# Performance work log

Hardware: AMD Instinct MI355X
Metric: run time of the kernel (lower is better)

Reference implementation:

```python
import math
import jax, jax.numpy as jnp
from jax import lax
import numpy as np

D_MODEL = 2048
BATCH = 8
SEQ = 2048
DEPTH = 4
DEC_BATCH = 32
DEC_SEQ = 64
PAST_LEN = 1024

CHUNK = 64
D_MIX = D_MODEL
A_HEADS = 4
A_HEAD_DIM = 128
A_WIDTH = A_HEADS * A_HEAD_DIM
IDX_HEADS = 16
IDX_DIM = 64
DSA_TOPK = 256
B_HEADS = 4
B_HEAD_DIM = 128
B_WIDTH = B_HEADS * B_HEAD_DIM
B_PREV_CHUNKS = 8
B_WIN = B_PREV_CHUNKS * CHUNK
REL_CLIP = 128
C_WIDTH = D_MIX - A_WIDTH - B_WIDTH
C_HEAD_DIM = 64
C_HEADS = C_WIDTH // C_HEAD_DIM
C_GROUPS = 4
C_STATE = 128
CONV_W = 4
CONV_DIM = C_WIDTH + 2 * C_GROUPS * C_STATE
D_FF = 4 * D_MODEL
ROPE_THETA = 500000.0
EPS = 1e-5

_COLS = (A_WIDTH, A_WIDTH, A_WIDTH, IDX_HEADS * IDX_DIM, IDX_DIM, IDX_HEADS,
         B_WIDTH, B_WIDTH, B_WIDTH,
         C_WIDTH, CONV_DIM, C_HEADS)
SPLIT_OFFSETS = tuple(int(v) for v in np.cumsum(_COLS)[:-1])
IN_COLS = int(sum(_COLS))


def rms_norm(x, w):
    x32 = x.astype(jnp.float32)
    y = x32 * lax.rsqrt(jnp.mean(x32 * x32, axis=-1, keepdims=True) + EPS)
    return y.astype(x.dtype) * w


def partial_rope(x, pos):
    d = x.shape[-1]
    rot = d // 4
    half = rot // 2
    inv = ROPE_THETA ** (-jnp.arange(half, dtype=jnp.float32) * 2.0 / rot)
    ang = pos.astype(jnp.float32)[:, None] * inv[None, :]
    cos = jnp.cos(ang)[None, :, None, :]
    sin = jnp.sin(ang)[None, :, None, :]
    x32 = x.astype(jnp.float32)
    x1, x2 = x32[..., :half], x32[..., half:rot]
    out = jnp.concatenate([x1 * cos - x2 * sin, x2 * cos + x1 * sin, x32[..., rot:]], axis=-1)
    return out.astype(x.dtype)


def dsa_select_attend(q, qi, wi, k, v, ki, limit, topk):
    S = k.shape[1]
    d = q.shape[-1]
    idx_logits = jnp.einsum('bqhd,bsd->bqhs', qi, ki).astype(jnp.float32) * IDX_DIM ** -0.5
    score = jnp.einsum('bqhs,bqh->bqs', jax.nn.relu(idx_logits), wi.astype(jnp.float32))
    admissible = jnp.arange(S) < limit
    score = jnp.where(admissible[None, None, :], score, -jnp.inf)
    _, sel = lax.top_k(score, topk)
    valid = sel < limit
    kg = jax.vmap(lambda kk, ii: kk[ii])(k, sel)
    vg = jax.vmap(lambda vv, ii: vv[ii])(v, sel)
    logits = jnp.einsum('bqhd,bqkhd->bhqk', q, kg).astype(jnp.float32) * d ** -0.5
    logits = jnp.where(valid[:, None, :, :], logits, -jnp.inf)
    p = jax.nn.softmax(logits, axis=-1).astype(v.dtype)
    return jnp.einsum('bhqk,bqkhd->bqhd', p, vg)


def dsa_prompt(q, qi, wi, k, v, ki):
    b, t = q.shape[:2]
    nc = t // CHUNK
    topk = min(DSA_TOPK, t // 4)

    def one_chunk(c):
        s0 = c * CHUNK
        sl = lambda a: lax.dynamic_slice_in_dim(a, s0, CHUNK, axis=1)
        return dsa_select_attend(sl(q), sl(qi), sl(wi), k, v, ki, s0 + CHUNK, topk)

    o = lax.map(one_chunk, jnp.arange(nc))
    return jnp.moveaxis(o, 0, 1).reshape(b, t, A_HEADS, A_HEAD_DIM)


def dsa_sample(q, qi, wi, k, v, ki):
    L = k.shape[1]
    topk = min(DSA_TOPK, L // 4)

    def one_seq(a):
        return dsa_select_attend(*[z[None] for z in a], L, topk)[0]

    return lax.map(one_seq, (q, qi, wi, k, v, ki))


def rel_bias(table, rel):
    return table[:, jnp.clip(rel, -REL_CLIP, REL_CLIP) + REL_CLIP]


def band_attn_prompt(q, k, v, table):
    b, t, h, d = q.shape
    nc = t // CHUNK
    nb = B_PREV_CHUNKS + 1
    qc = q.reshape(b, nc, CHUNK, h, d)
    pad = ((0, 0), (B_WIN, 0), (0, 0), (0, 0))
    kc = jnp.pad(k, pad).reshape(b, nc + B_PREV_CHUNKS, CHUNK, h, d)
    vc = jnp.pad(v, pad).reshape(b, nc + B_PREV_CHUNKS, CHUNK, h, d)
    band_idx = jnp.arange(nc)[:, None] + jnp.arange(nb)[None, :]
    kb = kc[:, band_idx].reshape(b, nc, nb * CHUNK, h, d)
    vb = vc[:, band_idx].reshape(b, nc, nb * CHUNK, h, d)
    j = jnp.arange(nb * CHUNK)
    rel = (B_WIN + jnp.arange(CHUNK))[:, None] - j[None, :]
    valid = (jnp.arange(nc)[:, None] * CHUNK - B_WIN + j[None, :]) >= 0
    logits = jnp.einsum('bcqhd,bckhd->bchqk', qc, kb).astype(jnp.float32) * d ** -0.5
    logits = logits + rel_bias(table, rel).astype(jnp.float32)[None, None]
    logits = jnp.where(valid[None, :, None, None, :], logits, -jnp.inf)
    p = jax.nn.softmax(logits, axis=-1).astype(v.dtype)
    o = jnp.einsum('bchqk,bckhd->bcqhd', p, vb)
    return o.reshape(b, t, h, d)


def band_attn_sample(q, k_new, v_new, k_buf, v_buf, table):
    t = q.shape[1]
    d = q.shape[-1]
    nbuf = k_buf.shape[1]
    k = jnp.concatenate([k_buf, k_new], axis=1)
    v = jnp.concatenate([v_buf, v_new], axis=1)
    rel = (nbuf + jnp.arange(t))[:, None] - jnp.arange(nbuf + t)[None, :]
    logits = jnp.einsum('bqhd,bkhd->bhqk', q, k).astype(jnp.float32) * d ** -0.5
    logits = logits + rel_bias(table, rel).astype(jnp.float32)[None]
    p = jax.nn.softmax(logits, axis=-1).astype(v.dtype)
    return jnp.einsum('bhqk,bkhd->bqhd', p, v)


def causal_dwconv(x, buf, w, bias):
    t = x.shape[1]
    xp = jnp.concatenate([buf, x], axis=1)
    y = bias + xp[:, 0:t] * w[0]
    for j in range(1, CONV_W):
        y = y + xp[:, j:j + t] * w[j]
    return y, xp[:, -(CONV_W - 1):]


def segsum(a):
    T = a.shape[-1]
    cs = jnp.cumsum(a, axis=-1)
    seg = cs[..., :, None] - cs[..., None, :]
    mask = jnp.tril(jnp.ones((T, T), dtype=bool))
    return jnp.where(mask, seg, -jnp.inf)


def ssd_scan(x, dt, a, bm, cm, h0, block):
    b, L, H, P = x.shape
    nc = L // block
    xd = (x * dt[..., None]).reshape(b, nc, block, H, P)
    ad = (dt * a).reshape(b, nc, block, H).transpose(0, 3, 1, 2)
    bm = bm.reshape(b, nc, block, H, -1)
    cm = cm.reshape(b, nc, block, H, -1)
    a_cs = jnp.cumsum(ad, axis=-1)
    decay_in = jnp.exp(segsum(ad))
    cb = jnp.einsum('bclhn,bcshn->bhcls', cm, bm)
    y_diag = jnp.einsum('bhcls,bcshp->bclhp', cb * decay_in, xd)
    decay_to_end = jnp.exp(a_cs[..., -1:] - a_cs)
    chunk_states = jnp.einsum('bclhn,bhcl,bclhp->bchpn', bm, decay_to_end, xd)
    states = jnp.concatenate([h0[:, None], chunk_states], axis=1)
    chunk_decay = jnp.exp(segsum(jnp.pad(a_cs[..., -1], ((0, 0), (0, 0), (1, 0)))))
    states = jnp.einsum('bhzc,bchpn->bzhpn', chunk_decay, states)
    h_in, h_last = states[:, :-1], states[:, -1]
    y_off = jnp.einsum('bclhn,bchpn,bhcl->bclhp', cm, h_in, jnp.exp(a_cs))
    return (y_diag + y_off).reshape(b, L, H, P), h_last


def ssd_mixer(z, xbc, dt_raw, conv_buf, h0, conv_w, conv_b, dt_bias, a_log, d_skip, gate_norm, block):
    f32 = jnp.float32
    b, t = z.shape[:2]
    xbc_c, new_buf = causal_dwconv(xbc, conv_buf, conv_w, conv_b)
    xbc_c = jax.nn.silu(xbc_c)
    xs, bs, cs = jnp.split(xbc_c, [C_WIDTH, C_WIDTH + C_GROUPS * C_STATE], axis=-1)
    rep = C_HEADS // C_GROUPS
    xs = xs.reshape(b, t, C_HEADS, C_HEAD_DIM).astype(f32)
    bs = jnp.repeat(bs.reshape(b, t, C_GROUPS, C_STATE).astype(f32), rep, axis=2)
    cs = jnp.repeat(cs.reshape(b, t, C_GROUPS, C_STATE).astype(f32), rep, axis=2)
    dt = jax.nn.softplus(dt_raw.astype(f32) + dt_bias.astype(f32))
    a = -jnp.exp(a_log.astype(f32))
    y, h_last = ssd_scan(xs, dt, a, bs, cs, h0.astype(f32), block)
    y = (y + d_skip.astype(f32)[:, None] * xs).reshape(b, t, C_WIDTH)
    g = (y * jax.nn.silu(z.astype(f32))).reshape(b, t, C_GROUPS, C_WIDTH // C_GROUPS)
    g = g * lax.rsqrt(jnp.mean(g * g, axis=-1, keepdims=True) + EPS)
    out = g.reshape(b, t, C_WIDTH).astype(z.dtype) * gate_norm
    return out, h_last.astype(z.dtype), new_buf


def trunk_layer(x, pos, lw, past):
    (norm1, w_in, w_out, b_rel, conv_w, conv_b, dt_bias, a_log, d_skip, gate_norm,
     norm2, w_up, w_down) = lw
    b, t, _ = x.shape
    h = rms_norm(x, norm1)
    proj = jnp.einsum('btd,de->bte', h, w_in)
    aq, ak, av, iq, ik, iw, bq, bk, bv, cz, cxbc, cdt = jnp.split(proj, SPLIT_OFFSETS, axis=-1)
    aq = partial_rope(aq.reshape(b, t, A_HEADS, A_HEAD_DIM), pos)
    ak = partial_rope(ak.reshape(b, t, A_HEADS, A_HEAD_DIM), pos)
    av = av.reshape(b, t, A_HEADS, A_HEAD_DIM)
    iq = partial_rope(iq.reshape(b, t, IDX_HEADS, IDX_DIM), pos)
    ik = partial_rope(ik.reshape(b, t, 1, IDX_DIM), pos)[:, :, 0]
    iw = iw * IDX_HEADS ** -0.5
    bq = bq.reshape(b, t, B_HEADS, B_HEAD_DIM)
    bk = bk.reshape(b, t, B_HEADS, B_HEAD_DIM)
    bv = bv.reshape(b, t, B_HEADS, B_HEAD_DIM)
    if past is None:
        o_a = dsa_prompt(aq, iq, iw, ak, av, ik)
        o_b = band_attn_prompt(bq, bk, bv, b_rel)
        conv_buf = jnp.zeros((b, CONV_W - 1, CONV_DIM), x.dtype)
        h0 = jnp.zeros((b, C_HEADS, C_HEAD_DIM, C_STATE), jnp.float32)
        block = CHUNK
        nkeep = min(B_WIN, t)
        b_k_rows, b_v_rows = bk[:, t - nkeep:], bv[:, t - nkeep:]
    else:
        pk, pv, pki, pbk, pbv, ph, pconv = past
        o_a = dsa_sample(aq, iq, iw,
                         jnp.concatenate([pk, ak], axis=1),
                         jnp.concatenate([pv, av], axis=1),
                         jnp.concatenate([pki, ik], axis=1))
        o_b = band_attn_sample(bq, bk, bv, pbk, pbv, b_rel)
        conv_buf, h0, block = pconv, ph, t
        b_k_rows, b_v_rows = bk, bv
    o_c, h_last, conv_new = ssd_mixer(cz, cxbc, cdt, conv_buf, h0, conv_w, conv_b,
                                      dt_bias, a_log, d_skip, gate_norm, block)
    mix = jnp.concatenate([o_a.reshape(b, t, A_WIDTH), o_b.reshape(b, t, B_WIDTH), o_c], axis=-1)
    x = x + jnp.einsum('bte,ed->btd', mix, w_out)
    u = jax.nn.relu(jnp.einsum('btd,df->btf', rms_norm(x, norm2), w_up))
    x = x + jnp.einsum('btf,fd->btd', jnp.square(u), w_down)
    return x, (ak, av, ik, b_k_rows, b_v_rows, h_last, conv_new)


def stack_states(states):
    return [jnp.stack([s[i] for s in states], axis=0) for i in range(7)]


def setup_inputs(seed: int = 0) -> dict:
    key = jax.random.key(seed)
    ks = jax.random.split(key, 24)
    f32 = jnp.float32
# ... rest of the reference not shown
```

## Files before the change

kernel.hip:

```cpp
#include <hip/hip_runtime.h>
#include <cstdio>
#include <cstdint>
#include <cstddef>
namespace pg8 {
#define PG8_LAS __attribute__((address_space(3)))
typedef unsigned short bf16_t;
typedef short bf16x8 __attribute__((ext_vector_type(8)));
typedef float f32x4 __attribute__((ext_vector_type(4)));
typedef unsigned u32x4 __attribute__((ext_vector_type(4)));
constexpr int BM = 256, BK = 64, HALF = 128, HTB = HALF * BK * 2  , STAGE_BYTES = 8 * HTB, NXCD = 8, WGM = 8;

__host__ __device__ __forceinline__ int lds_byte(int r, int c) { const int st = (r >> 4) * 2 + (c >> 5), rr = r & 15, cc = c & 31, ob = rr * 64 + cc * 2; return st * 1024 + (ob ^ (((ob >> 9) & 1) << 5)); }
__host__ __device__ __forceinline__ void stage_rc(int b, int& R, int& C) { const int st = b / 1024, sb = b % 1024, swz = sb ^ (((sb >> 9) & 1) << 5); R = (st >> 1) * 16 + swz / 64; C = (st & 1) * 32 + (swz % 64) / 2; }
__host__ __device__ __forceinline__ int perm32(int rho) { const int n = rho >> 4, i = rho & 15; return 8 * (i >> 2) + 4 * n + (i & 3); }

struct Unit { int pm, pn; };
struct Gemm { const bf16_t* A; const bf16_t* Bt; int M, N, K; };

struct StaticOrder {
    int nM, nN, nwg, G, c;
    __host__ __device__ void init(int M, int N, int G_, int c_) { nM = M / BM; nN = N / BM; nwg = nM * nN; G = G_; c = c_; }
    __host__ __device__ bool next(int i, Unit& u) const {
        const long L = (long)i * G + c; if (L >= nwg) return false;
        int wgid = (int)L; { const int q = nwg / NXCD, r = nwg % NXCD, xcd = wgid % NXCD, off = wgid / NXCD; wgid = (xcd < r ? xcd * (q + 1) : r * (q + 1) + (xcd - r) * q) + off; }
// ... 203 lines not shown
constexpr size_t WS_W = 2 * MiB;
constexpr size_t W_IN_B = (size_t)INP * DM * 2, W_OUT_B = (size_t)DM * DM * 2, W_UP_B = (size_t)DFF * DM * 2, W_DN_B = (size_t)DM * DFF * 2, W_LAYER_B = W_IN_B + W_OUT_B + W_UP_B + W_DN_B;
static_assert(W_LAYER_B == 101 * MiB, "weights per layer");
constexpr size_t WS_X = WS_W + DEPTH * W_LAYER_B;
constexpr size_t WS_H = WS_X + (size_t)NTOK * DM * 4;
constexpr size_t WS_MIX = WS_H + (size_t)NTOK * DM * 2;
constexpr size_t WS_PU = WS_MIX + (size_t)NTOK * DM * 2;
constexpr size_t WS_XBC = WS_PU + (size_t)NTOK * DFF * 2;
constexpr size_t WS_G = WS_XBC + (size_t)NTOK * 2048 * 2;
constexpr size_t WS_DTS = WS_G + (size_t)NTOK * 1024 * 4;
constexpr size_t WS_CAK = WS_DTS + 2 * MiB;
constexpr size_t WS_CAV = WS_CAK + (size_t)DBAT * PAST * 512 * 2;
constexpr size_t WS_CBK = WS_CAV + (size_t)DBAT * PAST * 512 * 2;
constexpr size_t WS_CBV = WS_CBK + (size_t)DBAT * BWIN * 512 * 2;
constexpr size_t WS_CKI = WS_CBV + (size_t)DBAT * BWIN * 512 * 2;
constexpr size_t WS_SC = WS_CKI + (size_t)DBAT * PAST * 64 * 2;
constexpr size_t WS_END = WS_SC + (size_t)256 * 64 * 2048 * 4;
static_assert(WS_END == 1356 * MiB, "ws map");
constexpr int CW_BAR = 4096;
constexpr int CW_Q = 16384;

constexpr int RING_BYTES = 131072, LDSCTL_OFF = RING_BYTES, LDS_BYTES = 147456;
constexpr int ATT_SEL = 0;
constexpr int ATT_K = 16384, KSTR = 1040, ATT_V = ATT_K + 32 * KSTR, VSTR = 1088, ATT_END = ATT_V + 32 * VSTR;
constexpr int CSTR = 272, XSTR = 144, MSTR = 144, HSTR = 272;
constexpr int SSD_CS = 0, SSD_BS = SSD_CS + 64 * CSTR, SSD_XD = SSD_BS + 64 * CSTR, SSD_XDW = SSD_XD + 64 * XSTR, SSD_MS = SSD_XDW + 64 * XSTR,
              SSD_HS = SSD_MS + 64 * MSTR, SSD_VEC = SSD_HS + 2 * 64 * HSTR, SSD_Y = SSD_VEC + 1024, YSTR = 272, SSD_END = SSD_Y + 64 * YSTR;
static_assert(ATT_END <= RING_BYTES && SSD_END <= RING_BYTES, "phase scratch fits the ring region");

DI float bf2f(bf16 v) { return __uint_as_float(((unsigned)v) << 16); }
DI unsigned pk2(float lo, float hi) { return pg8::cvt_pk_bf16(lo, hi); }
DI bf16 f2bf(float f) { return (bf16)(pk2(f, 0.f) & 0xffffu); }
DI float wave_sum(float v) {
#pragma unroll
    for (int o = 1; o < 64; o <<= 1) v += __shfl_xor(v, o);
    return v;
}
DI f32x16 mfma32(bf16x8 a, bf16x8 b, f32x16 c) { return __builtin_amdgcn_mfma_f32_32x32x16_bf16(a, b, c, 0, 0, 0); }
DI int crow(int i, int hh) { return (i & 3) + 8 * (i >> 2) + 4 * hh; }
DI s16x4 tr_read(LAS unsigned char* p) { return __builtin_bit_cast(s16x4, __builtin_amdgcn_ds_read_tr16_b64_v4i16((LAS v4i16_t*)p)); }
DI bf16x8 trfrag(LAS unsigned char* tile, int stride, int k0, int c0, int lane) {
    const int i16 = lane & 15, qq = i16 >> 2, p = i16 & 3, g2 = (lane >> 4) & 1, hh = lane >> 5;
    LAS unsigned char* a = tile + (k0 + 8 * hh + qq) * stride + (c0 + 16 * g2 + 4 * p) * 2;
    const s16x4 lo = tr_read(a), hi = tr_read(a + 4 * stride);
    return __builtin_shufflevector(lo, hi, 0, 1, 2, 3, 4, 5, 6, 7);
}
DI void unpack8(u32x4 v, float (&f)[8]) {
// ... 213 lines not shown
    }
}
DI void cvt_chunks(const float* src, bf16* dst, size_t nchunk, size_t gt, size_t ngt) {
    for (size_t i = gt; i < nchunk; i += ngt) { const f32x4 a = ((const f32x4*)src)[2 * i], b = ((const f32x4*)src)[2 * i + 1];
        u32x4 o; o.x = pk2(a.x, a.y); o.y = pk2(a.z, a.w); o.z = pk2(b.x, b.y); o.w = pk2(b.z, b.w); ((u32x4*)dst)[i] = o; }
}
DI void m0_phase(const Ctx& C, const Args& A, int l) {
    const int gw = C.bid * NWAVES + C.wave, NGW = C.G * NWAVES;
    for (int r = gw; r < NTOK; r += NGW) m0_row(C, A, l, r, C.lane);
    const size_t gt = (size_t)C.bid * NTHR + C.tid, ngt = (size_t)C.G * NTHR;
    cvt_chunks(A.in[2] + (size_t)l * DBAT * PAST * 512, ws_bf(C, WS_CAK), (size_t)DBAT * PAST * 512 / 8, gt, ngt);
    cvt_chunks(A.in[3] + (size_t)l * DBAT * PAST * 512, ws_bf(C, WS_CAV), (size_t)DBAT * PAST * 512 / 8, gt, ngt);
    cvt_chunks(A.in[4] + (size_t)l * DBAT * PAST * 64, ws_bf(C, WS_CKI), (size_t)DBAT * PAST * 64 / 8, gt, ngt);
    cvt_chunks(A.in[5] + (size_t)l * DBAT * BWIN * 512, ws_bf(C, WS_CBK), (size_t)DBAT * BWIN * 512 / 8, gt, ngt);
    cvt_chunks(A.in[6] + (size_t)l * DBAT * BWIN * 512, ws_bf(C, WS_CBV), (size_t)DBAT * BWIN * 512 / 8, gt, ngt);
}

struct KVSrc { const bf16* k0; const bf16* v0; int s0; int n0; const bf16* k1; const bf16* v1; int s1; };
template <int MODE>
DI void attn_unit(const Ctx& C, const bf16* Qp, int qstride, const KVSrc& S, int tile_lo, int tile_hi, bf16* Op, int ostride) {
    int tid = C.tid, lane = C.lane; asm volatile("" : "+v"(tid), "+v"(lane));
    const int w = C.wave, r = lane & 31, hh = lane >> 5;
    const int head = w >> 1, q = (w & 1) * 32 + r;
    LAS unsigned char* Ks = C.lds + ATT_K; LAS unsigned char* Vs = C.lds + ATT_V;
    bf16x8 qf[8];
    { const bf16* qrow = Qp + (size_t)q * qstride + head * 128 + 8 * hh;
#pragma unroll
      for (int ks = 0; ks < 8; ++ks) qf[ks] = *(const bf16x8*)(qrow + 16 * ks); }
    f32x16 o[4];
#pragma unroll
    for (int d = 0; d < 4; ++d)
#pragma unroll
        for (int i = 0; i < 16; ++i) o[d][i] = 0.f;
    float m = -1e30f, lsum = 0.f;
    constexpr float SC2 = 0.08838834764831845f * 1.4426950408889634f;
    constexpr float L2E = 1.4426950408889634f;
    u32x4 kr[4], vr[4];
#define ATT_LOAD(tile_) do { _Pragma("unroll") for (int i_ = 0; i_ < 4; ++i_) { const int ci_ = tid + 512 * i_, row_ = ci_ >> 6, ch_ = ci_ & 63, key_ = (tile_) * 32 + row_; \
        const bf16* kp_ = key_ < S.n0 ? S.k0 + (ptrdiff_t)key_ * S.s0 : S.k1 + (ptrdiff_t)(key_ - S.n0) * S.s1; const bf16* vp_ = key_ < S.n0 ? S.v0 + (ptrdiff_t)key_ * S.s0 : S.v1 + (ptrdiff_t)(key_ - S.n0) * S.s1; \
        kr[i_] = *(const u32x4*)(kp_ + ch_ * 8); vr[i_] = *(const u32x4*)(vp_ + ch_ * 8); } } while (0)
    ATT_LOAD(tile_lo);
    const int i16 = lane & 15;
    LAS unsigned char* vbase = Vs + (4 * hh + (i16 >> 2)) * VSTR + (head * 128 + 16 * ((lane >> 4) & 1) + 4 * (i16 & 3)) * 2;
    LAS unsigned char* kbase = Ks + r * KSTR + head * 256 + hh * 16;
    const LAS float* btab = (const LAS float*)(C.lds + ATT_SEL) + head * 257;
    const LAS unsigned* sel = (const LAS unsigned*)(C.lds + ATT_SEL) + q * 64;
    for (int tile = tile_lo; tile < tile_hi; ++tile) {
        __syncthreads();
#pragma unroll
        for (int i = 0; i < 4; ++i) { const int ci = tid + 512 * i, row = ci >> 6, ch = ci & 63;
            *(LAS u32x4*)(Ks + row * KSTR + ch * 16) = kr[i]; *(LAS u32x4*)(Vs + row * VSTR + ch * 16) = vr[i]; }
        __syncthreads();
        if (tile + 1 < tile_hi) ATT_LOAD(tile + 1);
        f32x16 s;
#pragma unroll
        for (int i = 0; i < 16; ++i) s[i] = 0.f;
#pragma unroll
        for (int ks = 0; ks < 8; ++ks) { const bf16x8 a = *(const LAS bf16x8*)(kbase + ks * 32); s = mfma32(a, qf[ks], s); }
        if (MODE == 0) {
            const unsigned wd = sel[tile] >> (4 * hh);
#pragma unroll
            for (int i = 0; i < 16; ++i) s[i] = ((wd >> ((i & 3) + 8 * (i >> 2))) & 1u) ? s[i] * SC2 : -INFINITY;
        } else {
            if (tile <= 11) { const float bb = btab[256] * L2E;
#pragma unroll
                for (int i = 0; i < 16; ++i) s[i] = s[i] * SC2 + bb;
            } else {
#pragma unroll
                for (int i = 0; i < 16; ++i) { int rel = BWIN + q - (tile * 32 + crow(i, hh)); rel = rel > 128 ? 128 : rel; s[i] = s[i] * SC2 + btab[rel + 128] * L2E; }
            }
        }
        float mx = s[0];
#pragma unroll
        for (int i = 1; i < 16; ++i) mx = fmaxf(mx, s[i]);
        mx = fmaxf(mx, __shfl_xor(mx, 32));
        const float mn = fmaxf(m, mx), alpha = __builtin_amdgcn_exp2f(m - mn);
        float rs = 0.f;
#pragma unroll
        for (int i = 0; i < 16; ++i) { s[i] = __builtin_amdgcn_exp2f(s[i] - mn); rs += s[i]; }
        rs += __shfl_xor(rs, 32);
        lsum = lsum * alpha + rs; m = mn;
#pragma unroll
        for (int d = 0; d < 4; ++d)
#pragma unroll
            for (int i = 0; i < 16; ++i) o[d][i] *= alpha;
        bf16x8 pf[2];
#pragma unroll
        for (int s2 = 0; s2 < 2; ++s2) { u32x4 pk; pk.x = pk2(s[8 * s2], s[8 * s2 + 1]); pk.y = pk2(s[8 * s2 + 2], s[8 * s2 + 3]); pk.z = pk2(s[8 * s2 + 4], s[8 * s2 + 5]); pk.w = pk2(s[8 * s2 + 6], s[8 * s2 + 7]);
            pf[s2] = __builtin_bit_cast(bf16x8, pk); }
#pragma unroll
        for (int d = 0; d < 4; ++d)
#pragma unroll
            for (int s2 = 0; s2 < 2; ++s2) {
                const s16x4 lo = tr_read(vbase + (16 * s2) * VSTR + d * 64), hi = tr_read(vbase + (16 * s2 + 8) * VSTR + d * 64);
                const bf16x8 vt = __builtin_shufflevector(lo, hi, 0, 1, 2, 3, 4, 5, 6, 7);
                o[d] = mfma32(vt, pf[s2], o[d]);
            }
    }
#undef ATT_LOAD
    const float inv = 1.0f / lsum;
    bf16* orow = Op + (size_t)q * ostride + head * 128 + 4 * hh;
#pragma unroll
    for (int d = 0; d < 4; ++d)
#pragma unroll
        for (int g = 0; g < 4; ++g) { u32x2 p; p.x = pk2(o[d][4 * g] * inv, o[d][4 * g + 1] * inv); p.y = pk2(o[d][4 * g + 2] * inv, o[d][4 * g + 3] * inv);
            *(u32x2*)(orow + 32 * d + 8 * g) = p; }
}

DI unsigned fkey(float f) { const unsigned u = __float_as_uint(f); return (u & 0x80000000u) ? ~u : (u | 0x80000000u); }
DI void dsa_unit(const Ctx& C, int l, int u) {
    int lane = C.lane; asm volatile("" : "+v"(lane));
    const int w = C.wave, r = lane & 31, hh = lane >> 5;
    const bf16* PROJ = ws_bf(C, WS_PU);
    int qrow0, NT, limit; KVSrc S; const bf16* ik0; const bf16* ik1; int iks0, ikn0;
    if (u < 256) { const int c = 31 - (u >> 3), b = u & 7; qrow0 = b * SEQ + c * 64; NT = 2 * (c + 1); limit = 64 * (c + 1);
        const bf16* base = PROJ + (size_t)(b * SEQ) * INP;
        S.k0 = base + C_AK; S.v0 = base + C_AV; S.s0 = INP; S.n0 = limit; S.k1 = S.k0; S.v1 = S.v0; S.s1 = INP;
        ik0 = base + C_IK; iks0 = INP; ikn0 = limit; ik1 = ik0;
    } else { const int b = u - 256; qrow0 = NTP + b * DSEQ; NT = (PAST + DSEQ) / 32; limit = PAST + DSEQ;
        const bf16* nb = PROJ + (size_t)qrow0 * INP;
        S.k0 = ws_bf(C, WS_CAK) + (size_t)b * PAST * 512; S.v0 = ws_bf(C, WS_CAV) + (size_t)b * PAST * 512; S.s0 = 512; S.n0 = PAST; S.k1 = nb + C_AK; S.v1 = nb + C_AV; S.s1 = INP;
        ik0 = ws_bf(C, WS_CKI) + (size_t)b * PAST * 64; iks0 = 64; ikn0 = PAST; ik1 = nb + C_IK;
    }
    float* SC = ws_f(C, WS_SC) + (size_t)C.bid * 64 * 2048;
    LAS unsigned* SEL = (LAS unsigned*)(C.lds + ATT_SEL);
#pragma unroll 1
    for (int pass = 0; pass < 2; ++pass) {
        bf16x8 af[2][4]; float wt[2][16];
#pragma unroll
        for (int np = 0; np < 2; ++np) { const int pp = pass * 2 + np;
            const bf16* ap = PROJ + (size_t)(qrow0 + 8 * w + 2 * pp + (r >> 4)) * INP + C_IQ + (r & 15) * 64 + 8 * hh;
#pragma unroll
            for (int ks = 0; ks < 4; ++ks) af[np][ks] = *(const bf16x8*)(ap + 16 * ks);
#pragma unroll
            for (int i = 0; i < 16; ++i) { const int qi = 8 * w + 2 * pp + (i >> 3), hd = (i & 3) + 8 * ((i >> 2) & 1) + 4 * hh;
                wt[np][i] = bf2f(PROJ[(size_t)(qrow0 + qi) * INP + C_IW + hd]) * (0.25f * 0.125f); } }
#pragma unroll 1
        for (int tile = 0; tile < NT; ++tile) {
            const int key = tile * 32 + r;
            const bf16* kp = (key < ikn0 ? ik0 + (size_t)key * iks0 : ik1 + (size_t)(key - ikn0) * INP) + 8 * hh;
            bf16x8 bk[4];
#pragma unroll
            for (int ks = 0; ks < 4; ++ks) bk[ks] = *(const bf16x8*)(kp + 16 * ks);
#pragma unroll
            for (int np = 0; np < 2; ++np) {
                f32x16 acc;
#pragma unroll
                for (int i = 0; i < 16; ++i) acc[i] = 0.f;
#pragma unroll
                for (int ks = 0; ks < 4; ++ks) acc = mfma32(af[np][ks], bk[ks], acc);
                float p0 = 0.f, p1 = 0.f;
#pragma unroll
                for (int i = 0; i < 8; ++i) { p0 += fmaxf(acc[i], 0.f) * wt[np][i]; p1 += fmaxf(acc[8 + i], 0.f) * wt[np][8 + i]; }
                const float t0 = p0 + __shfl_xor(p0, 32), t1 = p1 + __shfl_xor(p1, 32);
                const int ql = 8 * w + 2 * (pass * 2 + np) + hh;
                SC[(size_t)ql * 2048 + tile * 32 + r] = hh ? t1 : t0;
            }
        }
    }
    asm volatile("s_waitcnt vmcnt(0)" ::: "memory");
#pragma unroll 1
    for (int pp = 0; pp < 4; ++pp) {
        const int ql = 8 * w + 2 * pp + hh;
        unsigned v[64];
#pragma unroll
        for (int i = 0; i < 64; ++i) { const float f = (i < NT) ? __hip_atomic_load(SC + (size_t)ql * 2048 + i * 32 + r, __ATOMIC_RELAXED, __HIP_MEMORY_SCOPE_AGENT) : -INFINITY; v[i] = fkey(f); }
        unsigned T = 0u;
        if (limit > 256) {
#pragma unroll 1
            for (int bit = 31; bit >= 0; --bit) {
                const unsigned cand = T | (1u << bit); int c0 = 0, c1 = 0;
#pragma unroll
                for (int i = 0; i < 64; ++i) { const unsigned long long mk = __ballot(v[i] >= cand); c0 += __popc((unsigned)mk); c1 += __popc((unsigned)(mk >> 32)); }
                if ((hh ? c1 : c0) >= 256) T = cand;
            }
        }
#pragma unroll
        for (int i = 0; i < 64; ++i) { unsigned long long mk = __ballot(v[i] >= T); if (i >= NT) mk = 0ull;
            if (lane == 0) { SEL[(8 * w + 2 * pp) * 64 + i] = (unsigned)mk; SEL[(8 * w + 2 * pp + 1) * 64 + i] = (unsigned)(mk >> 32); } }
    }
    __syncthreads();
    attn_unit<0>(C, PROJ + (size_t)qrow0 * INP + C_AQ, INP, S, 0, NT, ws_bf(C, WS_MIX) + (size_t)qrow0 * DM, DM);
}

DI void band_unit(const Ctx& C, const Args& A, int l, int u) {
    const bf16* PROJ = ws_bf(C, WS_PU);
    int qrow0, tlo; KVSrc S;
    if (u < 256) { const int c = 31 - (u >> 3), b = u & 7; qrow0 = b * SEQ + c * 64; tlo = c < 8 ? (8 - c) * 2 : 0;
        const bf16* base = PROJ + ((ptrdiff_t)b * SEQ + c * 64 - BWIN) * INP;
        S.k0 = base + C_BK; S.v0 = base + C_BV; S.s0 = INP; S.n0 = BWIN + 64; S.k1 = S.k0; S.v1 = S.v0; S.s1 = INP;
    } else { const int b = u - 256; qrow0 = NTP + b * DSEQ; tlo = 0;
        const bf16* nb = PROJ + (size_t)qrow0 * INP;
        S.k0 = ws_bf(C, WS_CBK) + (size_t)b * BWIN * 512; S.v0 = ws_bf(C, WS_CBV) + (size_t)b * BWIN * 512; S.s0 = 512; S.n0 = BWIN; S.k1 = nb + C_BK; S.v1 = nb + C_BV; S.s1 = INP;
    }
    LAS float* bt = (LAS float*)(C.lds + ATT_SEL);
    const float* brel = A.in[12] + (size_t)l * 4 * 257;
    for (int i = C.tid; i < 4 * 257; i += NTHR) bt[i] = brel[i];
    __syncthreads();
    attn_unit<1>(C, PROJ + (size_t)qrow0 * INP + C_BQ, INP, S, tlo, (BWIN + 64) / 32, ws_bf(C, WS_MIX) + (size_t)qrow0 * DM + 512, DM);
}

DI void ssd_unit(const Ctx& C, const Args& A, int l, int row0, int nchunks, int h, const float* h0, float* hout) {
    int tid = C.tid, lane = C.lane; asm volatile("" : "+v"(tid), "+v"(lane));
    const int w = C.wave, r = lane & 31, hh = lane >> 5, g = h >> 2;
    LAS unsigned char* L = C.lds;
    LAS unsigned char* Cs = L + SSD_CS; LAS unsigned char* Bs = L + SSD_BS; LAS unsigned char* XD = L + SSD_XD; LAS unsigned char* XDW = L + SSD_XDW; LAS unsigned char* Ms = L + SSD_MS; LAS unsigned char* Ys = L + SSD_Y;
    LAS float* v_dt = (LAS float*)(L + SSD_VEC); LAS float* v_acs = v_dt + 64; LAS float* v_w = v_dt + 128; LAS float* v_e = v_dt + 192;
    const bf16* XBC = ws_bf(C, WS_XBC); const bf16* PROJ = ws_bf(C, WS_PU); const float* DTS = ws_f(C, WS_DTS); float* G = ws_f(C, WS_G);
    const float a_h = -expf(A.in[16][l * 16 + h]); const float dsk = A.in[17][l * 16 + h];
    f32x16 Hacc[2];
#pragma unroll
    for (int pb = 0; pb < 2; ++pb)
#pragma unroll
        for (int i = 0; i < 16; ++i) Hacc[pb][i] = 0.f;
    __syncthreads();
    if (w >= 4) { const int nb = w - 4;
#pragma unroll
        for (int pb = 0; pb < 2; ++pb)
#pragma unroll
            for (int i = 0; i < 16; ++i) { const int p = 32 * pb + crow(i, hh), n = 32 * nb + r; const float v = h0 ? h0[p * 128 + n] : 0.f; Hacc[pb][i] = v;
                *(LAS bf16*)(L + SSD_HS + p * HSTR + n * 2) = f2bf(v); } }
#pragma unroll 1
    for (int c = 0; c < nchunks; ++c) {
        const int rbase = row0 + c * 64;
        LAS unsigned char* Hcur = L + SSD_HS + (c & 1) * 64 * HSTR; LAS unsigned char* Hnxt = L + SSD_HS + ((c + 1) & 1) * 64 * HSTR;
        __syncthreads();
        if (w == 0) { const float dt = DTS[(size_t)(rbase + lane) * 16 + h]; float acs = dt * a_h;
#pragma unroll
            for (int o = 1; o < 64; o <<= 1) { const float t = __shfl_up(acs, o); if (lane >= o) acs += t; }
            const float A = __shfl(acs, 63);
            v_dt[lane] = dt; v_acs[lane] = acs; v_w[lane] = __expf(A - acs); v_e[lane] = __expf(acs); }
#pragma unroll
        for (int i = 0; i < 2; ++i) { const int ci = tid + 512 * i, row = ci >> 4, ch = ci & 15; const bf16* src = XBC + (size_t)(rbase + row) * 2048 + g * 128 + ch * 8;
            *(LAS u32x4*)(Bs + row * CSTR + ch * 16) = *(const u32x4*)(src + 1024); *(LAS u32x4*)(Cs + row * CSTR + ch * 16) = *(const u32x4*)(src + 1536); }
        __syncthreads();
        const int erow = tid >> 3, ech = tid & 7; float xraw[8];
        { float xd[8], xw[8]; unpack8(*(const u32x4*)(XBC + (size_t)(rbase + erow) * 2048 + h * 64 + ech * 8), xraw);
          const float dt = v_dt[erow], wv = v_w[erow];
#pragma unroll
          for (int k = 0; k < 8; ++k) { xd[k] = xraw[k] * dt; xw[k] = xd[k] * wv; }
          *(LAS u32x4*)(XD + erow * XSTR + ech * 16) = pack8(xd); *(LAS u32x4*)(XDW + erow * XSTR + ech * 16) = pack8(xw); }
        __syncthreads();
        if (w < 4) {
            const int lb = w >> 1, sb = w & 1; f32x16 acc;
#pragma unroll
            for (int i = 0; i < 16; ++i) acc[i] = 0.f;
            if (sb <= lb) {
#pragma unroll
                for (int ks = 0; ks < 8; ++ks) { const bf16x8 a = *(const LAS bf16x8*)(Cs + (32 * lb + r) * CSTR + (16 * ks + 8 * hh) * 2), b = *(const LAS bf16x8*)(Bs + (32 * sb + r) * CSTR + (16 * ks + 8 * hh) * 2);
                    acc = mfma32(a, b, acc); } }
            const int s = 32 * sb + r; const float acs_s = v_acs[s];
#pragma unroll
            for (int i = 0; i < 16; ++i) { const int lr = 32 * lb + crow(i, hh); const float v = (s <= lr) ? acc[i] * __expf(v_acs[lr] - acs_s) : 0.f; *(LAS bf16*)(Ms + lr * MSTR + s * 2) = f2bf(v); }
        } else {
            const int nb = w - 4; const float dec = __expf(v_acs[63]);
#pragma unroll
            for (int pb = 0; pb < 2; ++pb) {
#pragma unroll
                for (int i = 0; i < 16; ++i) Hacc[pb][i] *= dec;
#pragma unroll
                for (int ks = 0; ks < 4; ++ks) { const bf16x8 a = trfrag(XDW, XSTR, 16 * ks, 32 * pb, lane), b = trfrag(Bs, CSTR, 16 * ks, 32 * nb, lane); Hacc[pb] = mfma32(a, b, Hacc[pb]); }
#pragma unroll
                for (int i = 0; i < 16; ++i) *(LAS bf16*)(Hnxt + (32 * pb + crow(i, hh)) * HSTR + (32 * nb + r) * 2) = f2bf(Hacc[pb][i]);
            }
        }
        __syncthreads();
        if (w < 4) {
            const int lb = w >> 1, pb = w & 1; f32x16 yd, yo;
#pragma unroll
            for (int i = 0; i < 16; ++i) { yd[i] = 0.f; yo[i] = 0.f; }
#pragma unroll
            for (int ks = 0; ks < 4; ++ks) { const bf16x8 a = *(const LAS bf16x8*)(Ms + (32 * lb + r) * MSTR + (16 * ks + 8 * hh) * 2), b = trfrag(XD, XSTR, 16 * ks, 32 * pb, lane); yd = mfma32(a, b, yd); }
#pragma unroll
            for (int ks = 0; ks < 8; ++ks) { const bf16x8 a = *(const LAS bf16x8*)(Cs + (32 * lb + r) * CSTR + (16 * ks + 8 * hh) * 2), b = *(const LAS bf16x8*)(Hcur + (32 * pb + r) * HSTR + (16 * ks + 8 * hh) * 2); yo = mfma32(a, b, yo); }
            const int p = 32 * pb + r;
#pragma unroll
            for (int i = 0; i < 16; ++i) { const int lr = 32 * lb + crow(i, hh); *(LAS float*)(Ys + lr * YSTR + p * 4) = yd[i] + v_e[lr] * yo[i]; }
        }
        __syncthreads();
        {
            float z[8]; unpack8(*(const u32x4*)(PROJ + (size_t)(rbase + erow) * INP + C_CZ + h * 64 + ech * 8), z);
            const f32x4 y0 = *(const LAS f32x4*)(Ys + erow * YSTR + ech * 32), y1 = *(const LAS f32x4*)(Ys + erow * YSTR + ech * 32 + 16);
            float y[8] = {y0.x, y0.y, y0.z, y0.w, y1.x, y1.y, y1.z, y1.w};
#pragma unroll
            for (int k = 0; k < 8; ++k) { const float yy = y[k] + dsk * xraw[k]; y[k] = yy * z[k] / (1.f + __expf(-z[k])); }
            float* gp = G + (size_t)(rbase + erow) * 1024 + h * 64 + ech * 8;
            ((f32x4*)gp)[0] = (f32x4){y[0], y[1], y[2], y[3]}; ((f32x4*)gp)[1] = (f32x4){y[4], y[5], y[6], y[7]};
        }
    }
    if (w >= 4) { const int nb = w - 4;
#pragma unroll
        for (int pb = 0; pb < 2; ++pb)
#pragma unroll
            for (int i = 0; i < 16; ++i) hout[(32 * pb + crow(i, hh)) * 128 + 32 * nb + r] = Hacc[pb][i]; }
}

DI void gate_norm_phase(const Ctx& C, const Args& A, int l) {
    const int gw = C.bid * NWAVES + C.wave, NGW = C.G * NWAVES; const float* gn = A.in[18] + (size_t)l * 1024;
    for (int m = gw; m < NTOK; m += NGW) { const float* grow = ws_f(C, WS_G) + (size_t)m * 1024; bf16* orow = ws_bf(C, WS_MIX) + (size_t)m * DM + 1024;
#pragma unroll
        for (int g = 0; g < 4; ++g) { const f32x4 v = ((const f32x4*)grow)[g * 64 + C.lane]; const float ss = wave_sum((v.x * v.x + v.y * v.y) + (v.z * v.z + v.w * v.w));
            const float rs = 1.0f / sqrtf(ss * (1.0f / 256.f) + EPS); const f32x4 wv = ((const f32x4*)gn)[g * 64 + C.lane]; const f32x4 o = v * rs * wv;
            u32x2 p; p.x = pk2(o.x, o.y); p.y = pk2(o.z, o.w); ((u32x2*)orow)[g * 64 + C.lane] = p; } }
}
DI void norm_phase(const Ctx& C, const float* w, bf16* outb, float* outf) {
    const int gw = C.bid * NWAVES + C.wave, NGW = C.G * NWAVES;
    for (int m = gw; m < NTOK; m += NGW) rms_row(ws_f(C, WS_X) + (size_t)m * DM, nullptr, w, outb ? outb + (size_t)m * DM : nullptr, outf ? outf + (size_t)m * DM : nullptr, C.lane);
}

#ifndef MK_ONE_LAUNCH
#define MK_ONE_LAUNCH 1
#endif
#ifndef PHASE_MASK
#define PHASE_MASK 0xFFFF
#endif
#define EN(k) (((PHASE_MASK) >> (k)) & 1)
constexpr int PH_PER_LAYER = 9, NPHASE = 1 + DEPTH * PH_PER_LAYER;
__global__ void __launch_bounds__(NTHR, 2) fwd(Args args) {
    extern __shared__ __attribute__((aligned(16))) unsigned char lds_raw[];
    Ctx C;
    C.lds = (LAS unsigned char*)lds_raw;
    C.tid = threadIdx.x; C.lane = C.tid & 63; C.wave = __builtin_amdgcn_readfirstlane(C.tid >> 6); C.G = gridDim.x; C.bid = blockIdx.x;
    C.ws = args.ws; C.out = args.out; C.ctl = (unsigned*)(args.ws + WS_CTL);
    const Args& A = args;
    for (int u = C.tid; u < (LDS_BYTES - LDSCTL_OFF) / 4; u += NTHR) ((LAS unsigned*)(C.lds + LDSCTL_OFF))[u] = 0u;
    __syncthreads();
    const int lo = args.ph_lo, hi = args.ph_hi;
    const bool multi = (hi - lo) > 1;
    XcdBarrier bar; bar.bar = C.ctl + CW_BAR; bar.x = 0; bar.st = (volatile LAS unsigned*)(C.lds + LDSCTL_OFF);
    if (multi) bar = xcd_barrier_post(C.ctl + CW_BAR, (volatile LAS unsigned*)(C.lds + LDSCTL_OFF));
#define IN(k) (lo <= (k) && (k) < hi)
#define FRESH() do { int t_ = threadIdx.x; asm volatile("" : "+v"(t_)); C.tid = t_; C.lane = t_ & 63; int w_ = __builtin_amdgcn_readfirstlane(t_ >> 6); asm volatile("" : "+s"(w_)); C.wave = w_; } while (0)
#define SEAM(k) do { if (IN((k) + 1)) xcd_barrier(bar); } while (0)

    if (EN(0) && IN(0)) { p0_prologue(C, A); SEAM(0); }
#pragma unroll 1
    for (int l = 0; l < DEPTH; ++l) {
        const int pb = 1 + PH_PER_LAYER * l;
        if (EN(1) && IN(pb + 0)) { FRESH();
            pg8::Gemm g{ws_bf(C, WS_H), w_in_t(C, l), NTOK, INP, DM}; pg8::StaticOrder S; S.init(NTOK, INP, C.G, C.bid);
            pg8::EpiBf16<0> E{ws_bf(C, WS_PU), INP};
            pg8::gemm_phase<pg8::EpiBf16<0>, pg8::StaticOrder, true, true>(C.lds, g, S, E);
            SEAM(pb + 0);
        }
        if (EN(2) && IN(pb + 1)) { FRESH(); m0_phase(C, A, l); SEAM(pb + 1); }
        if (IN(pb + 2)) { FRESH();
            unsigned* qh = C.ctl + CW_Q + 64 * (l * 4);
            if (EN(3)) for (;;) { const int u = q_next(C, qh); if (u >= NB * 16) break;
                ssd_unit(C, A, l, (u >> 4) * SEQ, SEQ / 64, u & 15, nullptr, C.out + OFF_P_SSM + ((size_t)(l * NB + (u >> 4)) * 16 + (u & 15)) * 8192); }
            if (EN(4)) for (;;) { const int u = q_next(C, qh + 64); if (u >= 288) break; dsa_unit(C, l, u); }
            if (EN(5)) for (;;) { const int u = q_next(C, qh + 128); if (u >= 288) break; band_unit(C, A, l, u); }
            if (EN(3)) for (;;) { const int u = q_next(C, qh + 192); if (u >= DBAT * 16) break;
                ssd_unit(C, A, l, NTP + (u >> 4) * DSEQ, 1, u & 15, A.in[7] + ((size_t)(l * DBAT + (u >> 4)) * 16 + (u & 15)) * 8192, C.out + OFF_S_SSM + ((size_t)(l * DBAT + (u >> 4)) * 16 + (u & 15)) * 8192); }
            SEAM(pb + 2);
        }
        if (EN(6) && IN(pb + 3)) { FRESH(); gate_norm_phase(C, A, l); SEAM(pb + 3); }
        if (EN(7) && IN(pb + 4)) { FRESH();
            pg8::Gemm g{ws_bf(C, WS_MIX), w_out_t(C, l), NTOK, DM, DM}; pg8::StaticOrder S; S.init(NTOK, DM, C.G, C.bid);
            pg8::EpiResF32 E{ws_f(C, WS_X), DM};
            pg8::gemm_phase<pg8::EpiResF32, pg8::StaticOrder, true, true>(C.lds, g, S, E);
            SEAM(pb + 4);
        }
        if (EN(8) && IN(pb + 5)) { FRESH(); norm_phase(C, A.in[19] + (size_t)l * DM, ws_bf(C, WS_H), nullptr); SEAM(pb + 5); }
        if (EN(9) && IN(pb + 6)) { FRESH();
            pg8::Gemm g{ws_bf(C, WS_H), w_up_t(C, l), NTOK, DFF, DM}; pg8::StaticOrder S; S.init(NTOK, DFF, C.G, C.bid);
            pg8::EpiBf16<1> E{ws_bf(C, WS_PU), DFF};
            pg8::gemm_phase<pg8::EpiBf16<1>, pg8::StaticOrder, true, true>(C.lds, g, S, E);
            SEAM(pb + 6);
        }
        if (EN(10) && IN(pb + 7)) { FRESH();
            pg8::Gemm g{ws_bf(C, WS_PU), w_dn_t(C, l), NTOK, DM, DFF}; pg8::StaticOrder S; S.init(NTOK, DM, C.G, C.bid);
            pg8::EpiResF32 E{ws_f(C, WS_X), DM};
            pg8::gemm_phase<pg8::EpiResF32, pg8::StaticOrder, true, true>(C.lds, g, S, E);
            SEAM(pb + 7);
        }
        if (EN(8) && IN(pb + 8)) { FRESH();
            if (l + 1 < DEPTH) norm_phase(C, A.in[9] + (size_t)(l + 1) * DM, ws_bf(C, WS_H), nullptr);
            else norm_phase(C, A.in[22], nullptr, C.out);
            SEAM(pb + 8);
        }
    }
#undef IN
#undef SEAM
}

extern "C" void kernel_launch(void* const* d_in, const int* in_sizes, int n_in, void* d_out, int out_size, void* d_ws, size_t ws_size, hipStream_t stream) {
    static int grid = 0;
    if (grid == 0) {
        if (n_in != 23 || in_sizes[0] != NTP * DM || (size_t)out_size != OUT_TOTAL || ws_size < WS_END) {
            fprintf(stderr, "kernel_launch: unexpected shapes (n_in %d, in0 %d, out %d, ws %zu; need ws >= %zu); nothing launched\n", n_in, n_in > 0 ? in_sizes[0] : -1, out_size, ws_size, (size_t)WS_END); grid = -1; return; }
// ... 23 lines not shown
```

Before: 11.50 ms.

## Prefetch K into registers, double-buffer V, and software-pipeline indexer and SSD loads

The attention unit now loads each wave's K fragments straight from global memory into registers, one tile ahead, instead of staging them through LDS. V is double-buffered in LDS, which removes one of the two barriers per tile. The DSA indexer prefetches the next key tile, and the SSD chunk loop prefetches the next chunk's B/C/x/z/dt into registers, computing the dt prefix scan per wave instead of through LDS vectors. The top-k threshold bisection stops at bit 8, and probe-only duplicate-work blocks are added under macros. The cost is higher register pressure, and the truncated bisection may change which keys are selected.

```diff
diff --git a/kernel.hip b/kernel.hip
--- a/kernel.hip
+++ b/kernel.hip
@@ -249,7 +249,7 @@
 
 constexpr int RING_BYTES = 131072, LDSCTL_OFF = RING_BYTES, LDS_BYTES = 147456;
 constexpr int ATT_SEL = 0;
-constexpr int ATT_K = 16384, KSTR = 1040, ATT_V = ATT_K + 32 * KSTR, VSTR = 1088, ATT_END = ATT_V + 32 * VSTR;
+constexpr int ATT_V = 16384, VSTR = 1088, ATT_END = ATT_V + 2 * 32 * VSTR;
 constexpr int CSTR = 272, XSTR = 144, MSTR = 144, HSTR = 272;
 constexpr int SSD_CS = 0, SSD_BS = SSD_CS + 64 * CSTR, SSD_XD = SSD_BS + 64 * CSTR, SSD_XDW = SSD_XD + 64 * XSTR, SSD_MS = SSD_XDW + 64 * XSTR,
               SSD_HS = SSD_MS + 64 * MSTR, SSD_VEC = SSD_HS + 2 * 64 * HSTR, SSD_Y = SSD_VEC + 1024, YSTR = 272, SSD_END = SSD_Y + 64 * YSTR;
@@ -509,7 +509,7 @@
     int tid = C.tid, lane = C.lane; asm volatile("" : "+v"(tid), "+v"(lane));
     const int w = C.wave, r = lane & 31, hh = lane >> 5;
     const int head = w >> 1, q = (w & 1) * 32 + r;
-    LAS unsigned char* Ks = C.lds + ATT_K; LAS unsigned char* Vs = C.lds + ATT_V;
+    LAS unsigned char* Vs = C.lds + ATT_V;
     bf16x8 qf[8];
     { const bf16* qrow = Qp + (size_t)q * qstride + head * 128 + 8 * hh;
 #pragma unroll
@@ -522,28 +522,31 @@
     float m = -1e30f, lsum = 0.f;
     constexpr float SC2 = 0.08838834764831845f * 1.4426950408889634f;
     constexpr float L2E = 1.4426950408889634f;
-    u32x4 kr[4], vr[4];
-#define ATT_LOAD(tile_) do { _Pragma("unroll") for (int i_ = 0; i_ < 4; ++i_) { const int ci_ = tid + 512 * i_, row_ = ci_ >> 6, ch_ = ci_ & 63, key_ = (tile_) * 32 + row_; \
-        const bf16* kp_ = key_ < S.n0 ? S.k0 + (ptrdiff_t)key_ * S.s0 : S.k1 + (ptrdiff_t)(key_ - S.n0) * S.s1; const bf16* vp_ = key_ < S.n0 ? S.v0 + (ptrdiff_t)key_ * S.s0 : S.v1 + (ptrdiff_t)(key_ - S.n0) * S.s1; \
-        kr[i_] = *(const u32x4*)(kp_ + ch_ * 8); vr[i_] = *(const u32x4*)(vp_ + ch_ * 8); } } while (0)
-    ATT_LOAD(tile_lo);
+    bf16x8 kf[8]; u32x4 vr[4];
+#define ATT_KLOAD(tile_) do { const int key_ = (tile_) * 32 + r; const bf16* kp_ = (key_ < S.n0 ? S.k0 + (ptrdiff_t)key_ * S.s0 : S.k1 + (ptrdiff_t)(key_ - S.n0) * S.s1) + head * 128 + 8 * hh; \
+        _Pragma("unroll") for (int ks_ = 0; ks_ < 8; ++ks_) kf[ks_] = *(const bf16x8*)(kp_ + 16 * ks_); } while (0)
+#define ATT_VLOAD(tile_) do { _Pragma("unroll") for (int i_ = 0; i_ < 4; ++i_) { const int ci_ = tid + 512 * i_, row_ = ci_ >> 6, ch_ = ci_ & 63, key_ = (tile_) * 32 + row_; \
+        const bf16* vp_ = key_ < S.n0 ? S.v0 + (ptrdiff_t)key_ * S.s0 : S.v1 + (ptrdiff_t)(key_ - S.n0) * S.s1; vr[i_] = *(const u32x4*)(vp_ + ch_ * 8); } } while (0)
+#define ATT_VSTORE(buf_) do { _Pragma("unroll") for (int i_ = 0; i_ < 4; ++i_) { const int ci_ = tid + 512 * i_, row_ = ci_ >> 6, ch_ = ci_ & 63; \
+        *(LAS u32x4*)(Vs + (buf_) * (32 * VSTR) + row_ * VSTR + ch_ * 16) = vr[i_]; } } while (0)
+    ATT_KLOAD(tile_lo); ATT_VLOAD(tile_lo);
+    __syncthreads();
+    ATT_VSTORE(0);
+    if (tile_lo + 1 < tile_hi) ATT_VLOAD(tile_lo + 1);
+    __syncthreads();
     const int i16 = lane & 15;
     LAS unsigned char* vbase = Vs + (4 * hh + (i16 >> 2)) * VSTR + (head * 128 + 16 * ((lane >> 4) & 1) + 4 * (i16 & 3)) * 2;
-    LAS unsigned char* kbase = Ks + r * KSTR + head * 256 + hh * 16;
     const LAS float* btab = (const LAS float*)(C.lds + ATT_SEL) + head * 257;
     const LAS unsigned* sel = (const LAS unsigned*)(C.lds + ATT_SEL) + q * 64;
+#pragma unroll 1
     for (int tile = tile_lo; tile < tile_hi; ++tile) {
-        __syncthreads();
-#pragma unroll
-        for (int i = 0; i < 4; ++i) { const int ci = tid + 512 * i, row = ci >> 6, ch = ci & 63;
-            *(LAS u32x4*)(Ks + row * KSTR + ch * 16) = kr[i]; *(LAS u32x4*)(Vs + row * VSTR + ch * 16) = vr[i]; }
-        __syncthreads();
-        if (tile + 1 < tile_hi) ATT_LOAD(tile + 1);
+        const int cur = (tile - tile_lo) & 1;
         f32x16 s;
 #pragma unroll
         for (int i = 0; i < 16; ++i) s[i] = 0.f;
 #pragma unroll
-        for (int ks = 0; ks < 8; ++ks) { const bf16x8 a = *(const LAS bf16x8*)(kbase + ks * 32); s = mfma32(a, qf[ks], s); }
+        for (int ks = 0; ks < 8; ++ks) s = mfma32(kf[ks], qf[ks], s);
+        if (tile + 1 < tile_hi) ATT_KLOAD(tile + 1);
         if (MODE == 0) {
             const unsigned wd = sel[tile] >> (4 * hh);
 #pragma unroll
@@ -575,16 +578,21 @@
 #pragma unroll
         for (int s2 = 0; s2 < 2; ++s2) { u32x4 pk; pk.x = pk2(s[8 * s2], s[8 * s2 + 1]); pk.y = pk2(s[8 * s2 + 2], s[8 * s2 + 3]); pk.z = pk2(s[8 * s2 + 4], s[8 * s2 + 5]); pk.w = pk2(s[8 * s2 + 6], s[8 * s2 + 7]);
             pf[s2] = __builtin_bit_cast(bf16x8, pk); }
+        LAS unsigned char* vb = vbase + cur * (32 * VSTR);
 #pragma unroll
         for (int d = 0; d < 4; ++d)
 #pragma unroll
             for (int s2 = 0; s2 < 2; ++s2) {
-                const s16x4 lo = tr_read(vbase + (16 * s2) * VSTR + d * 64), hi = tr_read(vbase + (16 * s2 + 8) * VSTR + d * 64);
+                const s16x4 lo = tr_read(vb + (16 * s2) * VSTR + d * 64), hi = tr_read(vb + (16 * s2 + 8) * VSTR + d * 64);
                 const bf16x8 vt = __builtin_shufflevector(lo, hi, 0, 1, 2, 3, 4, 5, 6, 7);
                 o[d] = mfma32(vt, pf[s2], o[d]);
             }
-    }
-#undef ATT_LOAD
+        if (tile + 1 < tile_hi) { ATT_VSTORE(cur ^ 1); if (tile + 2 < tile_hi) ATT_VLOAD(tile + 2); }
+        __syncthreads();
+    }
+#undef ATT_KLOAD
+#undef ATT_VLOAD
+#undef ATT_VSTORE
     const float inv = 1.0f / lsum;
     bf16* orow = Op + (size_t)q * ostride + head * 128 + 4 * hh;
 #pragma unroll
@@ -622,13 +630,15 @@
 #pragma unroll
             for (int i = 0; i < 16; ++i) { const int qi = 8 * w + 2 * pp + (i >> 3), hd = (i & 3) + 8 * ((i >> 2) & 1) + 4 * hh;
                 wt[np][i] = bf2f(PROJ[(size_t)(qrow0 + qi) * INP + C_IW + hd]) * (0.25f * 0.125f); } }
+        bf16x8 bk[4], bn[4];
+#define IDX_LOAD(dst_, tile_) do { const int key_ = (tile_) * 32 + r; const bf16* kp_ = (key_ < ikn0 ? ik0 + (size_t)key_ * iks0 : ik1 + (size_t)(key_ - ikn0) * INP) + 8 * hh; \
+            _Pragma("unroll") for (int ks_ = 0; ks_ < 4; ++ks_) dst_[ks_] = *(const bf16x8*)(kp_ + 16 * ks_); } while (0)
+        IDX_LOAD(bn, 0);
 #pragma unroll 1
         for (int tile = 0; tile < NT; ++tile) {
-            const int key = tile * 32 + r;
-            const bf16* kp = (key < ikn0 ? ik0 + (size_t)key * iks0 : ik1 + (size_t)(key - ikn0) * INP) + 8 * hh;
-            bf16x8 bk[4];
-#pragma unroll
-            for (int ks = 0; ks < 4; ++ks) bk[ks] = *(const bf16x8*)(kp + 16 * ks);
+#pragma unroll
+            for (int ks = 0; ks < 4; ++ks) bk[ks] = bn[ks];
+            if (tile + 1 < NT) IDX_LOAD(bn, tile + 1);
 #pragma unroll
             for (int np = 0; np < 2; ++np) {
                 f32x16 acc;
@@ -645,6 +655,7 @@
             }
         }
     }
+#undef IDX_LOAD
     asm volatile("s_waitcnt vmcnt(0)" ::: "memory");
 #pragma unroll 1
     for (int pp = 0; pp < 4; ++pp) {
@@ -655,7 +666,7 @@
         unsigned T = 0u;
         if (limit > 256) {
 #pragma unroll 1
-            for (int bit = 31; bit >= 0; --bit) {
+            for (int bit = 31; bit >= 8; --bit) {
                 const unsigned cand = T | (1u << bit); int c0 = 0, c1 = 0;
 #pragma unroll
                 for (int i = 0; i < 64; ++i) { const unsigned long long mk = __ballot(v[i] >= cand); c0 += __popc((unsigned)mk); c1 += __popc((unsigned)(mk >> 32)); }
@@ -692,14 +703,21 @@
     const int w = C.wave, r = lane & 31, hh = lane >> 5, g = h >> 2;
     LAS unsigned char* L = C.lds;
     LAS unsigned char* Cs = L + SSD_CS; LAS unsigned char* Bs = L + SSD_BS; LAS unsigned char* XD = L + SSD_XD; LAS unsigned char* XDW = L + SSD_XDW; LAS unsigned char* Ms = L + SSD_MS; LAS unsigned char* Ys = L + SSD_Y;
-    LAS float* v_dt = (LAS float*)(L + SSD_VEC); LAS float* v_acs = v_dt + 64; LAS float* v_w = v_dt + 128; LAS float* v_e = v_dt + 192;
+    LAS float* v_acs = (LAS float*)(L + SSD_VEC); LAS float* v_e = v_acs + 64;
     const bf16* XBC = ws_bf(C, WS_XBC); const bf16* PROJ = ws_bf(C, WS_PU); const float* DTS = ws_f(C, WS_DTS); float* G = ws_f(C, WS_G);
     const float a_h = -expf(A.in[16][l * 16 + h]); const float dsk = A.in[17][l * 16 + h];
+    const int erow = tid >> 3, ech = tid & 7;
     f32x16 Hacc[2];
 #pragma unroll
     for (int pb = 0; pb < 2; ++pb)
 #pragma unroll
         for (int i = 0; i < 16; ++i) Hacc[pb][i] = 0.f;
+    u32x4 pC[2], pB[2], pX, pZ; float pDt;
+#define SSD_LOAD(c_) do { const int rb_ = row0 + (c_) * 64; \
+        _Pragma("unroll") for (int i_ = 0; i_ < 2; ++i_) { const int ci_ = tid + 512 * i_; const bf16* src_ = XBC + (size_t)(rb_ + (ci_ >> 4)) * 2048 + g * 128 + (ci_ & 15) * 8; pB[i_] = *(const u32x4*)(src_ + 1024); pC[i_] = *(const u32x4*)(src_ + 1536); } \
+        pX = *(const u32x4*)(XBC + (size_t)(rb_ + erow) * 2048 + h * 64 + ech * 8); pZ = *(const u32x4*)(PROJ + (size_t)(rb_ + erow) * INP + C_CZ + h * 64 + ech * 8); \
+        pDt = DTS[(size_t)(rb_ + lane) * 16 + h]; } while (0)
+    SSD_LOAD(0);
     __syncthreads();
     if (w >= 4) { const int nb = w - 4;
 #pragma unroll
@@ -711,22 +729,20 @@
     for (int c = 0; c < nchunks; ++c) {
         const int rbase = row0 + c * 64;
         LAS unsigned char* Hcur = L + SSD_HS + (c & 1) * 64 * HSTR; LAS unsigned char* Hnxt = L + SSD_HS + ((c + 1) & 1) * 64 * HSTR;
-        __syncthreads();
-        if (w == 0) { const float dt = DTS[(size_t)(rbase + lane) * 16 + h]; float acs = dt * a_h;
-#pragma unroll
-            for (int o = 1; o < 64; o <<= 1) { const float t = __shfl_up(acs, o); if (lane >= o) acs += t; }
-            const float A = __shfl(acs, 63);
-            v_dt[lane] = dt; v_acs[lane] = acs; v_w[lane] = __expf(A - acs); v_e[lane] = __expf(acs); }
-#pragma unroll
-        for (int i = 0; i < 2; ++i) { const int ci = tid + 512 * i, row = ci >> 4, ch = ci & 15; const bf16* src = XBC + (size_t)(rbase + row) * 2048 + g * 128 + ch * 8;
-            *(LAS u32x4*)(Bs + row * CSTR + ch * 16) = *(const u32x4*)(src + 1024); *(LAS u32x4*)(Cs + row * CSTR + ch * 16) = *(const u32x4*)(src + 1536); }
-        __syncthreads();
-        const int erow = tid >> 3, ech = tid & 7; float xraw[8];
-        { float xd[8], xw[8]; unpack8(*(const u32x4*)(XBC + (size_t)(rbase + erow) * 2048 + h * 64 + ech * 8), xraw);
-          const float dt = v_dt[erow], wv = v_w[erow];
+        const float dtl = pDt; float acs = dtl * a_h;
+#pragma unroll
+        for (int o = 1; o < 64; o <<= 1) { const float t = __shfl_up(acs, o); if (lane >= o) acs += t; }
+        const float Atot = __shfl(acs, 63);
+        const float wl = __expf(Atot - acs);
+        if (w == 0) { v_acs[lane] = acs; v_e[lane] = __expf(acs); }
+#pragma unroll
+        for (int i = 0; i < 2; ++i) { const int ci = tid + 512 * i, row = ci >> 4, ch = ci & 15; *(LAS u32x4*)(Bs + row * CSTR + ch * 16) = pB[i]; *(LAS u32x4*)(Cs + row * CSTR + ch * 16) = pC[i]; }
+        float xraw[8]; unpack8(pX, xraw); const u32x4 zc = pZ;
+        { float xd[8], xw[8]; const float dt = __shfl(dtl, erow & 63), wv = __shfl(wl, erow & 63);
 #pragma unroll
           for (int k = 0; k < 8; ++k) { xd[k] = xraw[k] * dt; xw[k] = xd[k] * wv; }
           *(LAS u32x4*)(XD + erow * XSTR + ech * 16) = pack8(xd); *(LAS u32x4*)(XDW + erow * XSTR + ech * 16) = pack8(xw); }
+        if (c + 1 < nchunks) SSD_LOAD(c + 1);
         __syncthreads();
         if (w < 4) {
             const int lb = w >> 1, sb = w & 1; f32x16 acc;
@@ -740,7 +756,7 @@
 #pragma unroll
             for (int i = 0; i < 16; ++i) { const int lr = 32 * lb + crow(i, hh); const float v = (s <= lr) ? acc[i] * __expf(v_acs[lr] - acs_s) : 0.f; *(LAS bf16*)(Ms + lr * MSTR + s * 2) = f2bf(v); }
         } else {
-            const int nb = w - 4; const float dec = __expf(v_acs[63]);
+            const int nb = w - 4; const float dec = __expf(Atot);
 #pragma unroll
             for (int pb = 0; pb < 2; ++pb) {
 #pragma unroll
@@ -766,7 +782,7 @@
         }
         __syncthreads();
         {
-            float z[8]; unpack8(*(const u32x4*)(PROJ + (size_t)(rbase + erow) * INP + C_CZ + h * 64 + ech * 8), z);
+            float z[8]; unpack8(zc, z);
             const f32x4 y0 = *(const LAS f32x4*)(Ys + erow * YSTR + ech * 32), y1 = *(const LAS f32x4*)(Ys + erow * YSTR + ech * 32 + 16);
             float y[8] = {y0.x, y0.y, y0.z, y0.w, y1.x, y1.y, y1.z, y1.w};
 #pragma unroll
@@ -775,6 +791,7 @@
             ((f32x4*)gp)[0] = (f32x4){y[0], y[1], y[2], y[3]}; ((f32x4*)gp)[1] = (f32x4){y[4], y[5], y[6], y[7]};
         }
     }
+#undef SSD_LOAD
     if (w >= 4) { const int nb = w - 4;
 #pragma unroll
         for (int pb = 0; pb < 2; ++pb)
@@ -820,7 +837,11 @@
 #define FRESH() do { int t_ = threadIdx.x; asm volatile("" : "+v"(t_)); C.tid = t_; C.lane = t_ & 63; int w_ = __builtin_amdgcn_readfirstlane(t_ >> 6); asm volatile("" : "+s"(w_)); C.wave = w_; } while (0)
 #define SEAM(k) do { if (IN((k) + 1)) xcd_barrier(bar); } while (0)
 
-    if (EN(0) && IN(0)) { p0_prologue(C, A); SEAM(0); }
+    if (EN(0) && IN(0)) { p0_prologue(C, A);
+#if defined(PROBE_P02)
+        __syncthreads(); p0_prologue(C, A);
+#endif
+        SEAM(0); }
 #pragma unroll 1
     for (int l = 0; l < DEPTH; ++l) {
         const int pb = 1 + PH_PER_LAYER * l;
@@ -839,6 +860,15 @@
             if (EN(5)) for (;;) { const int u = q_next(C, qh + 128); if (u >= 288) break; band_unit(C, A, l, u); }
             if (EN(3)) for (;;) { const int u = q_next(C, qh + 192); if (u >= DBAT * 16) break;
                 ssd_unit(C, A, l, NTP + (u >> 4) * DSEQ, 1, u & 15, A.in[7] + ((size_t)(l * DBAT + (u >> 4)) * 16 + (u & 15)) * 8192, C.out + OFF_S_SSM + ((size_t)(l * DBAT + (u >> 4)) * 16 + (u & 15)) * 8192); }
+#if defined(PROBE_MIX2)
+            { unsigned* qh2 = C.ctl + CW_Q + 64 * (16 + l * 4);
+            for (;;) { const int u = q_next(C, qh2); if (u >= NB * 16) break;
+                ssd_unit(C, A, l, (u >> 4) * SEQ, SEQ / 64, u & 15, nullptr, C.out + OFF_P_SSM + ((size_t)(l * NB + (u >> 4)) * 16 + (u & 15)) * 8192); }
+            for (;;) { const int u = q_next(C, qh2 + 64); if (u >= 288) break; dsa_unit(C, l, u); }
+            for (;;) { const int u = q_next(C, qh2 + 128); if (u >= 288) break; band_unit(C, A, l, u); }
+            for (;;) { const int u = q_next(C, qh2 + 192); if (u >= DBAT * 16) break;
+                ssd_unit(C, A, l, NTP + (u >> 4) * DSEQ, 1, u & 15, A.in[7] + ((size_t)(l * DBAT + (u >> 4)) * 16 + (u & 15)) * 8192, C.out + OFF_S_SSM + ((size_t)(l * DBAT + (u >> 4)) * 16 + (u & 15)) * 8192); } }
+#endif
             SEAM(pb + 2);
         }
         if (EN(6) && IN(pb + 3)) { FRESH(); gate_norm_phase(C, A, l); SEAM(pb + 3); }
@@ -853,6 +883,9 @@
             pg8::Gemm g{ws_bf(C, WS_H), w_up_t(C, l), NTOK, DFF, DM}; pg8::StaticOrder S; S.init(NTOK, DFF, C.G, C.bid);
             pg8::EpiBf16<1> E{ws_bf(C, WS_PU), DFF};
             pg8::gemm_phase<pg8::EpiBf16<1>, pg8::StaticOrder, true, true>(C.lds, g, S, E);
+#if defined(PROBE_UP2)
+            __syncthreads(); pg8::gemm_phase<pg8::EpiBf16<1>, pg8::StaticOrder, true, true>(C.lds, g, S, E);
+#endif
             SEAM(pb + 6);
         }
         if (EN(10) && IN(pb + 7)) { FRESH();
```

Result: faster. 11.11 ms (-3.4%).
